# Kernel tuning notes

Measured on AMD Instinct MI355X. Metric: run time of the kernel, lower is better.

Reference implementation:

```python
import math
import jax, jax.numpy as jnp
from jax import lax
import numpy as np

D_MODEL = 1024
BATCH = 4
SEQ = 8192
DEPTH = 2
DEC_BATCH = 32
DEC_SEQ = 1
PAST_LEN = 16384

D_MIX = D_MODEL
POOL_WINDOWS = (2, 4, 8, 16)
N_POOL_GROUPS = len(POOL_WINDOWS)
D_POOL = D_MIX // 4
POOL_GROUP = D_POOL // N_POOL_GROUPS
POOL_BUF = max(POOL_WINDOWS) - 1

HEAD_DIM = 64
N_ATT_HEADS = (D_MIX // 4) // HEAD_DIM
D_ATT = N_ATT_HEADS * HEAD_DIM
DILATED = ((128, 1), (512, 4), (2048, 16))
ATT_WIN = max(w for w, _ in DILATED)
ATT_BLOCK = 128
ROPE_THETA = 10000.0

D_SSM = D_MIX - D_POOL - D_ATT
SSM_HEAD_DIM = 64
N_SSM_HEADS = D_SSM // SSM_HEAD_DIM
SSM_STATE = 128
SSM_GROUPS = 2
CONV_WIDTH = 4
SSM_CHUNK = 128
D_CONV = D_SSM + 2 * SSM_GROUPS * SSM_STATE
D_IN_PROJ = D_POOL + 3 * D_ATT + D_SSM + D_CONV + N_SSM_HEADS

D_FF = ((8 * D_MODEL // 3 + 127) // 128) * 128
RMS_EPS = 1e-6


def rms_norm(x, g):
    xf = x.astype(jnp.float32)
    y = xf * lax.rsqrt(jnp.mean(xf * xf, -1, keepdims=True) + RMS_EPS)
    return (y * g.astype(jnp.float32)).astype(x.dtype)


def swiglu(x, w_gate, w_up, w_down):
    return jnp.matmul(jax.nn.silu(jnp.matmul(x, w_gate)) * jnp.matmul(x, w_up), w_down)


def rope(x, pos):
    half = x.shape[-1] // 2
    inv = ROPE_THETA ** (-jnp.arange(half, dtype=jnp.float32) / half)
    ang = pos.astype(jnp.float32)[:, None] * inv[None]
    cos = jnp.cos(ang)[None, :, None, :]
    sin = jnp.sin(ang)[None, :, None, :]
    x1, x2 = x[..., :half], x[..., half:]
    return jnp.concatenate([x1 * cos - x2 * sin, x2 * cos + x1 * sin], -1)


def split_proj(proj):
    cuts = np.cumsum([D_POOL, D_ATT, D_ATT, D_ATT, D_SSM, D_CONV]).tolist()
    return jnp.split(proj, cuts, axis=-1)


def pool_mix(u, pos, pool_w, pool_scale):
    n, L, _ = u.shape
    pad = max(POOL_WINDOWS)
    cs = jnp.pad(jnp.cumsum(u, axis=1), ((0, 0), (pad, 0), (0, 0)))
    means = []
    for g, w in enumerate(POOL_WINDOWS):
        c = cs[:, :, g * POOL_GROUP:(g + 1) * POOL_GROUP]
        s = c[:, pad:pad + L] - c[:, pad - w:pad - w + L]
        cnt = jnp.minimum(w, pos + 1).astype(jnp.float32)
        means.append(s / cnt[None, :, None])
    d = jnp.stack(means, 2) - u.reshape(n, L, N_POOL_GROUPS, POOL_GROUP)
    y = jnp.einsum('nlgc,gcd->nlgd', d, pool_w).reshape(n, L, D_POOL)
    return y * pool_scale


def dilated_branch_prompt(q, k, v, dil, n_back):
    b, S, h, e = q.shape
    L = S // dil
    nb = -(-L // ATT_BLOCK)
    Lp = nb * ATT_BLOCK

    def to_res(t):
        return jnp.pad(t.reshape(b, L, dil, h, e), ((0, 0), (0, Lp - L), (0, 0), (0, 0), (0, 0)))

    def band(t):
        tp = jnp.pad(t, ((0, 0), (ATT_BLOCK, 0), (0, 0), (0, 0), (0, 0)))
        prev = tp[:, :Lp].reshape(b, nb, ATT_BLOCK, dil, h, e)
        cur = t.reshape(b, nb, ATT_BLOCK, dil, h, e)
        return jnp.concatenate([prev, cur], 2)

    qb = to_res(q).reshape(b, nb, ATT_BLOCK, dil, h, e)
    kb, vb = band(to_res(k)), band(to_res(v))
    s = jnp.einsum('bnqrhe,bnkrhe->bnrhqk', qb, kb) / math.sqrt(e)
    i = jnp.arange(ATT_BLOCK)[:, None]
    j = jnp.arange(2 * ATT_BLOCK)[None]
    dist = ATT_BLOCK + i - j
    blk = jnp.arange(nb)[:, None, None]
    valid = (dist >= 0) & (dist <= n_back) & ((blk > 0) | (j >= ATT_BLOCK))
    s = jnp.where(valid[None, :, None, None], s, -jnp.inf)
    m = jnp.max(s, -1, keepdims=True)
    p = jnp.exp(s - m)
    l = jnp.sum(p, -1, keepdims=True)
    o = jnp.einsum('bnrhqk,bnkrhe->bnqrhe', p / l, vb)
    lse = jnp.transpose((m + jnp.log(l))[..., 0], (0, 1, 4, 2, 3))
    o = o.reshape(b, Lp, dil, h, e)[:, :L].reshape(b, S, h, e)
    lse = lse.reshape(b, Lp, dil, h)[:, :L].reshape(b, S, h)
    return o, lse


def dilated_branch_sample(q, kc, vc, dil, n_back, lb):
    T, e = q.shape[1], q.shape[-1]
    idx = lb + jnp.arange(T)[:, None] - dil * jnp.arange(n_back + 1)[None]
    valid = idx >= 0
    idx = jnp.maximum(idx, 0)
    kg, vg = kc[:, idx], vc[:, idx]
    s = jnp.einsum('nthe,ntjhe->nthj', q, kg) / math.sqrt(e)
    s = jnp.where(valid[None, :, None, :], s, -jnp.inf)
    m = jnp.max(s, -1, keepdims=True)
    p = jnp.exp(s - m)
    l = jnp.sum(p, -1, keepdims=True)
    o = jnp.einsum('nthj,ntjhe->nthe', p / l, vg)
    return o, (m + jnp.log(l))[..., 0]


def combine_by_denominator(outs, lses):
    wts = jax.nn.softmax(jnp.stack(lses, 0), axis=0)
    return jnp.einsum('gnth,gnthe->nthe', wts, jnp.stack(outs, 0))


def causal_conv(u, w, bias):
    L = u.shape[1] - (CONV_WIDTH - 1)
    return sum(u[:, t:t + L] * w[t] for t in range(CONV_WIDTH)) + bias


def split_ssm(u):
    n, L, _ = u.shape
    gn = SSM_GROUPS * SSM_STATE
    xs = u[..., :D_SSM].reshape(n, L, N_SSM_HEADS, SSM_HEAD_DIM)
    bm = u[..., D_SSM:D_SSM + gn].reshape(n, L, SSM_GROUPS, SSM_STATE)
    cm = u[..., D_SSM + gn:].reshape(n, L, SSM_GROUPS, SSM_STATE)
    return xs, bm, cm


def ssd_chunked(x, dt, a, bm, cm):
    b, S, H, P = x.shape
    G, N = bm.shape[2], bm.shape[3]
    J = H // G
    Q = SSM_CHUNK
    nc = S // Q
    xc = x.reshape(b, nc, Q, G, J, P)
    dtc = dt.reshape(b, nc, Q, G, J)
    bc = bm.reshape(b, nc, Q, G, N)
    cc = cm.reshape(b, nc, Q, G, N)
    acs = jnp.cumsum(dtc * a.reshape(G, J), axis=2)
    diff = acs[:, :, :, None] - acs[:, :, None]
    causal = jnp.tril(jnp.ones((Q, Q), bool))
    decay = jnp.exp(jnp.where(causal[:, :, None, None], diff, -jnp.inf))
    cb = jnp.einsum('bclgn,bcsgn->bclsg', cc, bc)
    mat = cb[..., None] * decay * dtc[:, :, None]
    y_diag = jnp.einsum('bclsgj,bcsgjp->bclgjp', mat, xc)
    decay_end = jnp.exp(acs[:, :, -1:] - acs)
    states = jnp.einsum('bclgn,bclgj,bclgjp->bcgjpn', bc, decay_end * dtc, xc)
    chunk_decay = jnp.exp(acs[:, :, -1])

    def step(h, inp):
        st, dec = inp
        return dec[..., None, None] * h + st, h

    h0 = jnp.zeros((b, G, J, P, N), x.dtype)
    h_last, h_prev = lax.scan(step, h0, (jnp.moveaxis(states, 1, 0), jnp.moveaxis(chunk_decay, 1, 0)))
    h_prev = jnp.moveaxis(h_prev, 0, 1)
    y_off = jnp.einsum('bclgn,bcgjpn,bclgj->bclgjp', cc, h_prev, jnp.exp(acs))
    return (y_diag + y_off).reshape(b, S, H, P), h_last.reshape(b, H, P, N)


def ssd_recurrent(x, dt, a, bm, cm, h0):
    J = x.shape[2] // bm.shape[2]
    bh = jnp.repeat(bm, J, axis=2)
    ch = jnp.repeat(cm, J, axis=2)

    def step(h, inp):
        xt, dtt, bt, ct = inp
        h = jnp.exp(dtt * a)[..., None, None] * h + (dtt[..., None] * xt)[..., None] * bt[:, :, None, :]
        return h, jnp.einsum('nhpk,nhk->nhp', h, ct)

    h_last, ys = lax.scan(step, h0, tuple(jnp.moveaxis(t, 1, 0) for t in (x, dt, bh, ch)))
    return jnp.moveaxis(ys, 0, 1), h_last


def ssm_gate_norm(y, xs, z, d_skip, ssm_norm):
    n, L = xs.shape[:2]
    y = (y + d_skip[:, None] * xs).reshape(n, L, D_SSM) * jax.nn.silu(z)
    yg = y.reshape(n, L, SSM_GROUPS, D_SSM // SSM_GROUPS)
    yg = yg * lax.rsqrt(jnp.mean(yg * yg, -1, keepdims=True) + RMS_EPS)
    return yg.reshape(n, L, D_SSM) * ssm_norm


def mixer_prompt(hn, w_in, pool_w, pool_scale, conv_w, conv_b, dt_bias, a_log, d_skip, ssm_norm, w_out):
    n, L, _ = hn.shape
    xa, q, k, v, z, xbc, dtr = split_proj(jnp.matmul(hn, w_in).astype(jnp.float32))
    pos = jnp.arange(L)
    ya = pool_mix(xa, pos, pool_w, pool_scale)
    q = rope(q.reshape(n, L, N_ATT_HEADS, HEAD_DIM), pos)
    k = rope(k.reshape(n, L, N_ATT_HEADS, HEAD_DIM), pos)
    v = v.reshape(n, L, N_ATT_HEADS, HEAD_DIM)
    outs, lses = [], []
    for win, dil in DILATED:
        o, lse = dilated_branch_prompt(q, k, v, dil, win // dil)
        outs.append(o)
        lses.append(lse)
    yb = combine_by_denominator(outs, lses).reshape(n, L, D_ATT)
    u = jax.nn.silu(causal_conv(jnp.pad(xbc, ((0, 0), (CONV_WIDTH - 1, 0), (0, 0))), conv_w, conv_b))
    xs, bm, cm = split_ssm(u)
    dt = jax.nn.softplus(dtr + dt_bias)
    y, h_last = ssd_chunked(xs, dt, -jnp.exp(a_log.astype(jnp.float32)), bm, cm)
    yc = ssm_gate_norm(y, xs, z, d_skip, ssm_norm)
    out = jnp.matmul(jnp.concatenate([ya, yb, yc], -1).astype(hn.dtype), w_out)
    wb = min(ATT_WIN, L)
    return out, (xa[:, -POOL_BUF:], k[:, -wb:], v[:, -wb:], xbc[:, -(CONV_WIDTH - 1):], h_last)


def mixer_sample(hn, c_pool, c_k, c_v, s_conv, s_ssm, w_in, pool_w, pool_scale, conv_w, conv_b,
                 dt_bias, a_log, d_skip, ssm_norm, w_out):
    n, T, _ = hn.shape
    f32 = jnp.float32
    xa, q, k, v, z, xbc, dtr = split_proj(jnp.matmul(hn, w_in).astype(f32))
    pos = PAST_LEN + jnp.arange(T)
    xa_cat = jnp.concatenate([c_pool.astype(f32), xa], 1)
    pos_cat = PAST_LEN - POOL_BUF + jnp.arange(POOL_BUF + T)
    ya = pool_mix(xa_cat, pos_cat, pool_w, pool_scale)[:, POOL_BUF:]
    q = rope(q.reshape(n, T, N_ATT_HEADS, HEAD_DIM), pos)
    k = rope(k.reshape(n, T, N_ATT_HEADS, HEAD_DIM), pos)
    v = v.reshape(n, T, N_ATT_HEADS, HEAD_DIM)
    lb = c_k.shape[1]
    kc = jnp.concatenate([c_k.astype(f32), k], 1)
    vc = jnp.concatenate([c_v.astype(f32), v], 1)
    outs, lses = [], []
    for win, dil in DILATED:
        o, lse = dilated_branch_sample(q, kc, vc, dil, win // dil, lb)
        outs.append(o)
        lses.append(lse)
    yb = combine_by_denominator(outs, lses).reshape(n, T, D_ATT)
# ... rest of the reference not shown
```

## Files before the change

### kernel.hip

```cpp
#include <hip/hip_runtime.h>
#include <hip/hip_cooperative_groups.h>
#include <cstdio>
#include <cstdint>
namespace cg = cooperative_groups;

typedef unsigned short bf16_t;
typedef short bf16x8 __attribute__((ext_vector_type(8)));
typedef float f32x4 __attribute__((ext_vector_type(4)));

#define NT 512
constexpr int MP = 32768;
constexpr int MS = 32;
constexpr int MTOK = MP + MS;
constexpr int MPAD = 33024;
constexpr int DM = 1024, DFF = 2816, NPROJ = 2560, WINLD = 2568;
constexpr float EPS = 1e-6f;

constexpr size_t SZ_WGU = 5632ull * 1024 * 2, SZ_WD = 1024ull * 2816 * 2, SZ_WIN = 2560ull * 1024 * 2, SZ_WOUT = 1024ull * 1024 * 2;
constexpr size_t OFF_WGU1 = 0, OFF_WD1 = OFF_WGU1 + SZ_WGU, OFF_WIN = OFF_WD1 + SZ_WD, OFF_WOUT = OFF_WIN + SZ_WIN,
                 OFF_WGU2 = OFF_WOUT + SZ_WOUT, OFF_WD2 = OFF_WGU2 + SZ_WGU, LAYER_W = OFF_WD2 + SZ_WD;
constexpr size_t WS_XB = 2 * LAYER_W;
constexpr size_t WS_HB = WS_XB + (size_t)MPAD * 1024 * 2;
constexpr size_t WS_CAT = WS_HB + (size_t)MPAD * 2816 * 2;
constexpr size_t WS_OG = WS_CAT + (size_t)MPAD * 1024 * 2;
// ... 310 lines not shown
        for (int ai = 0; ai < 2; ++ai)
#pragma unroll
            for (int m = 0; m < 4; ++m) rs[ai][m] = rsl[ai * 128 + wr * 64 + m * 16 + fr];
#pragma unroll
        for (int ai = 0; ai < 2; ++ai)
#pragma unroll
            for (int m = 0; m < 4; ++m) {
                const int row = brow + ai * 128 + wr * 64 + m * 16 + fr;
#pragma unroll
                for (int bj = 0; bj < 2; ++bj) {
                    const f32x4 a0 = acc[ai][bj][m][0] * rs[ai][m], a1 = acc[ai][bj][m][1] * rs[ai][m];
                    uint4 o; o.x = pk2(a0[0], a0[1]); o.y = pk2(a0[2], a0[3]); o.z = pk2(a1[0], a1[1]); o.w = pk2(a1[2], a1[3]);
                    *(uint4*)(P + (size_t)row * ld + bcol + bj * 128 + wc * 32 + fq * 8) = o;
                }
            }
    }
};

template <int NB, bool RS, int NKS, class Fin>
__device__ __forceinline__ void skinny_task(const bf16_t* __restrict__ A, int lda, const bf16_t* __restrict__ Bt, int K, int brow0, int brow1, const bf16_t* Xs, const Fin& fin) {
    SMEM_DECL;
    float* red = (float*)smem;
    float* rsd = red + 8 * NB * 2 * 64 * 4;
    const int tid = otid(), lane = tid & 63, w = tid >> 6, fr = lane & 15, fq = lane >> 4;
    const int kw = K >> 3;
    f32x4 acc[NB][2];
#pragma unroll
    for (int nb = 0; nb < NB; ++nb) { acc[nb][0] = (f32x4){0.f, 0.f, 0.f, 0.f}; acc[nb][1] = (f32x4){0.f, 0.f, 0.f, 0.f}; }
    __syncthreads();
    float rsv[4];
    if (RS) {
#pragma unroll
        for (int rr = 0; rr < 4; ++rr) {
            const bf16_t* xr = Xs + (size_t)(w * 4 + rr) * DM;
            float ss = 0.f;
#pragma unroll
            for (int i = 0; i < 2; ++i) { const uint4 v = *(const uint4*)(xr + i * 512 + lane * 8);
                ss += lo16(v.x) * lo16(v.x) + hi16(v.x) * hi16(v.x) + lo16(v.y) * lo16(v.y) + hi16(v.y) * hi16(v.y) + lo16(v.z) * lo16(v.z) + hi16(v.z) * hi16(v.z) + lo16(v.w) * lo16(v.w) + hi16(v.w) * hi16(v.w); }
            rsv[rr] = ss;
        }
    }
    {
        bf16x8 a0[NKS], a1[NKS], b0[NKS], b1[NKS];
#pragma unroll
        for (int ks = 0; ks < NKS; ++ks) {
            const int k0 = w * kw + ks * 32 + fq * 8;
            a0[ks] = *(const bf16x8*)(A + (size_t)fr * lda + k0); a1[ks] = *(const bf16x8*)(A + (size_t)(16 + fr) * lda + k0);
// ... 73 lines not shown
            wdt[e] = h < 8 ? f2bf(p->in[I_WIN][((size_t)L * 1024 + k) * WINLD + 2560 + h] * p->in[I_MIXN][L * 1024 + k]) : (bf16_t)0; }
    }
    __syncthreads();
}

__device__ void cache_copy_phase(KP p) {
    constexpr unsigned per = 2047u * 256u / 4u;
    constexpr unsigned total = 128u * per;
    const unsigned stride = gridDim.x * NT;
    const float* ck = p->in[I_CK]; const float* cv = p->in[I_CV]; float* out = p->out;
#define CC_IDX(j) unsigned i##j = ib + (j) * stride; i##j = i##j < total ? i##j : total - 1u; \
    const unsigned seg##j = i##j / per, e##j = i##j % per, kv##j = seg##j >> 6, ln##j = seg##j & 63u; \
    const float4* s##j = (const float4*)((kv##j ? cv : ck) + (size_t)ln##j * 2048 * 256 + 256) + e##j; \
    float4* d##j = (float4*)(out + (kv##j ? O_VS : O_KS) + (size_t)ln##j * 2048 * 256) + e##j;
    for (unsigned ib = blockIdx.x * NT + otid(); ib < total; ib += 8u * stride) {
        CC_IDX(0) CC_IDX(1) CC_IDX(2) CC_IDX(3) CC_IDX(4) CC_IDX(5) CC_IDX(6) CC_IDX(7)
        const float4 v0 = *s0, v1 = *s1, v2 = *s2, v3 = *s3, v4 = *s4, v5 = *s5, v6 = *s6, v7 = *s7;
        *d0 = v0; *d1 = v1; *d2 = v2; *d3 = v3; *d4 = v4; *d5 = v5; *d6 = v6; *d7 = v7;
    }
#undef CC_IDX
}

__device__ void copy_phase(KP p, bf16_t* XB, float* PART) {
    const int lane = otid() & 63, wave = otid() >> 6;
    const int nw = gridDim.x * 8;
    for (int row0 = blockIdx.x * 8 + wave; row0 < MTOK; row0 += 4 * nw) {
        float4 v[4][4];
#pragma unroll
        for (int r = 0; r < 4; ++r) {
            int row = row0 + r * nw; row = row < MTOK ? row : MTOK - 1;
            const float* src = row < MP ? p->in[I_XP] + (size_t)row * DM : p->in[I_XS] + (size_t)(row - MP) * DM;
#pragma unroll
            for (int i = 0; i < 4; ++i) v[r][i] = *(const float4*)(src + i * 256 + lane * 4);
        }
#pragma unroll
        for (int r = 0; r < 4; ++r) {
            int row = row0 + r * nw; row = row < MTOK ? row : MTOK - 1;
            float ss = 0.f;
#pragma unroll
            for (int i = 0; i < 4; ++i) ss += v[r][i].x * v[r][i].x + v[r][i].y * v[r][i].y + v[r][i].z * v[r][i].z + v[r][i].w * v[r][i].w;
            ss = wave_sum(ss);
#pragma unroll
            for (int i = 0; i < 4; ++i) { uint2 o; o.x = pk2(v[r][i].x, v[r][i].y); o.y = pk2(v[r][i].z, v[r][i].w); *(uint2*)(XB + (size_t)row * DM + i * 256 + lane * 4) = o; }
            if (row < MP && lane < 16) PART[(size_t)row * 16 + lane] = lane == 0 ? ss : 0.f;
        }
    }
}
__device__ void final_phase(KP p, const bf16_t* XB, float* Y) {
    const int lane = otid() & 63, wave = otid() >> 6;
    const int nw = gridDim.x * 8;
    float4 gv[4];
#pragma unroll
    for (int i = 0; i < 4; ++i) gv[i] = *(const float4*)(p->in[I_FINN] + i * 256 + lane * 4);
    for (int row0 = blockIdx.x * 8 + wave; row0 < MTOK; row0 += 4 * nw) {
        uint2 u[4][4];
#pragma unroll
        for (int r = 0; r < 4; ++r) {
            int row = row0 + r * nw; row = row < MTOK ? row : MTOK - 1;
#pragma unroll
            for (int i = 0; i < 4; ++i) u[r][i] = *(const uint2*)(XB + (size_t)row * DM + i * 256 + lane * 4);
        }
#pragma unroll
        for (int r = 0; r < 4; ++r) {
            int row = row0 + r * nw; row = row < MTOK ? row : MTOK - 1;
            float4 v[4]; float ss = 0.f;
#pragma unroll
            for (int i = 0; i < 4; ++i) { v[i] = make_float4(lo16(u[r][i].x), hi16(u[r][i].x), lo16(u[r][i].y), hi16(u[r][i].y)); ss += v[i].x * v[i].x + v[i].y * v[i].y + v[i].z * v[i].z + v[i].w * v[i].w; }
            ss = wave_sum(ss);
            const float rstd = rsqrtf(ss * (1.f / 1024.f) + EPS);
#pragma unroll
            for (int i = 0; i < 4; ++i) { float4 o; o.x = v[i].x * rstd * gv[i].x; o.y = v[i].y * rstd * gv[i].y; o.z = v[i].z * rstd * gv[i].z; o.w = v[i].w * rstd * gv[i].w;
                *(float4*)(Y + (size_t)row * DM + i * 256 + lane * 4) = o; }
        }
    }
}

__device__ void prep_phase(KP p, int L, bf16_t* PROJ, bf16_t* U, bf16_t* CAT, const bf16_t* XB, const float* PART, float* DT) {
    SMEM_DECL;
    float* PW = (float*)smem; float* XA = PW + 16384; float* Dm = XA + 31 * 256; float* CS = Dm + 4096; float* INV = CS + 1024; float* DTP = INV + 32;
    const int tid = otid(), lane = tid & 63, w = tid >> 6, fr = lane & 15, fq = lane >> 4;
    __syncthreads();
    bf16_t* PWT = (bf16_t*)PW;
    bf16_t* DmB = (bf16_t*)Dm;
    for (int i = tid; i < 16384; i += NT) { const int gg = i >> 12, c = (i >> 6) & 63, dd = i & 63; PWT[(gg * 64 + 32 * (dd >> 5) + 16 * ((dd >> 2) & 1) + 4 * ((dd >> 3) & 3) + (dd & 3)) * 72 + c] = f2bf(p->in[I_POOLW][L * 16384 + i]); }
    if (tid < 32) INV[tid] = rope_inv(tid);
    __syncthreads();
    float* out = p->out;
    const bf16_t* wdt = (const bf16_t*)(p->ws + WS_WDT) + (size_t)L * 16 * 1024;
    const int tiles_per = 8 * ((256 + gridDim.x - 1) / gridDim.x);
    for (int tile = blockIdx.x * tiles_per; tile < 2048 && tile < (blockIdx.x + 1) * tiles_per; ++tile) {
        const int token0 = tile * 16, b = token0 >> 13, t0 = token0 & 8191;
        bf16x8 da[4], db[4];
#pragma unroll
        for (int ks = 0; ks < 4; ++ks) { const int k0 = w * 128 + ks * 32 + fq * 8;
            da[ks] = *(const bf16x8*)(XB + (size_t)(token0 + fr) * DM + k0); db[ks] = *(const bf16x8*)(wdt + fr * 1024 + k0); }
        uint4 xav[2];
#pragma unroll
        for (int it = 0; it < 2; ++it) { const int id = tid + it * NT, rr = id >> 5, ch = id & 31, t = t0 - 15 + rr;
            xav[it] = zero4();
            if (id < 992 && t >= 0) xav[it] = *(const uint4*)(PROJ + (size_t)(b * 8192 + t) * NPROJ + ch * 8); }
        const int r_tk = tid >> 5, r_rest = tid & 31, r_qk = r_rest >> 4, r_h = (r_rest >> 2) & 3, r_i0 = (r_rest & 3) * 8;
        bf16_t* rbase = PROJ + (size_t)(token0 + r_tk) * NPROJ + 256 + r_qk * 256 + r_h * 64 + r_i0;
        const uint4 rxa = *(const uint4*)rbase, rxb = *(const uint4*)(rbase + 32);
        uint4 vld = zero4();
        if (t0 >= 6144) vld = *(const uint4*)(PROJ + (size_t)(token0 + (tid >> 5)) * NPROJ + 768 + (tid & 31) * 8);
        const int q4 = tid >> 7, c0 = (tid & 127) * 8;
        uint4 xr[7];
#pragma unroll
        for (int rr = 0; rr < 7; ++rr) { const int tt = t0 + q4 * 4 - 3 + rr;
            xr[rr] = zero4();
            if (tt >= 0) xr[rr] = *(const uint4*)(PROJ + (size_t)(b * 8192 + tt) * NPROJ + 1536 + c0); }
        {
// ... 170 lines not shown
        if (qk == 1) { float* ks = out + O_KS + (((size_t)ln * 2048 + 2047) * 4 + h) * 64; ks[i] = r1; ks[i + 32] = r2; }
        out[O_VS + ((size_t)ln * 2048 + 2047) * 256 + tid] = bf2f(PROJ[row * NPROJ + 768 + tid]);
    }
    for (int c = tid; c < 1024; c += NT) {
        const float* sc = p->in[I_SCONV] + (size_t)ln * 3 * 1024;
        const float* cw = p->in[I_CONVW] + (size_t)L * 4 * 1024;
        const float xnew = bf2f(PROJ[row * NPROJ + 1536 + c]);
        const float s0 = sc[c], s1 = sc[1024 + c], s2 = sc[2048 + c];
        const float acc = p->in[I_CONVB][L * 1024 + c] + s0 * cw[c] + s1 * cw[1024 + c] + s2 * cw[2048 + c] + xnew * cw[3072 + c];
        U[row * DM + c] = f2bf(silu(acc));
        float* cs = out + O_CONVS + (size_t)ln * 3 * 1024;
        cs[c] = s1; cs[1024 + c] = s2; cs[2048 + c] = xnew;
    }
    __syncthreads();
}

struct AttnPf { uint4 k[4], v[4]; bf16x8 q[2]; };
__device__ __forceinline__ void attn_decode(int a, int& b, int& h, int& br, int& dsh, int& r, int& n) {
    const int bh = a / 192, rem = a % 192, idx = rem & 63; br = rem >> 6;
    b = bh >> 2; h = bh & 3; dsh = br * 2; const int nb = 64 >> dsh; r = idx / nb; n = idx % nb;
}
__device__ __forceinline__ void attn_load(int a, const bf16_t* PROJ, int tid, AttnPf& pf) {
    int b, h, br, dsh, r, n; attn_decode(a, b, h, br, dsh, r, n);
    const int lane = tid & 63, w = tid >> 6, fr = lane & 15, fq = lane >> 4;
#pragma unroll
    for (int it = 0; it < 4; ++it) {
        const int id = tid + it * NT, rowk = id >> 3, ch = id & 7, lk = (n - 1) * 128 + rowk;
        pf.k[it] = zero4();
        if (lk >= 0) pf.k[it] = *(const uint4*)(PROJ + (size_t)(b * 8192 + (lk << dsh) + r) * NPROJ + 512 + h * 64 + ch * 8);
    }
#pragma unroll
    for (int it = 0; it < 4; ++it) {
        const int id = tid + it * NT, key = id & 255, ch = id >> 8, lk = (n - 1) * 128 + key;
        pf.v[it] = zero4();
        if (lk >= 0) pf.v[it] = *(const uint4*)(PROJ + (size_t)(b * 8192 + (lk << dsh) + r) * NPROJ + 768 + h * 64 + ch * 8);
    }
    const int qi = 16 * w + fr, lq = n * 128 + qi;
    const size_t tq = (size_t)b * 8192 + ((size_t)lq << dsh) + r;
#pragma unroll
    for (int ks = 0; ks < 2; ++ks) pf.q[ks] = *(const bf16x8*)(PROJ + tq * NPROJ + 256 + h * 64 + ks * 32 + fq * 8);
}
__device__ void attn_items(int a0, int astep, const bf16_t* PROJ, bf16_t* OG, float* LSE) {
    SMEM_DECL;
    bf16_t* Ks = (bf16_t*)smem;
    bf16_t* Vt = (bf16_t*)(smem + 272 * 144);
    const int tid = otid(), lane = tid & 63, w = tid >> 6, fr = lane & 15, fq = lane >> 4;
    AttnPf pf;
    if (a0 < 3072) attn_load(a0, PROJ, tid, pf);
#pragma unroll 1
    for (int a = a0; a < 3072; a += astep) {
        int b, h, br, dsh, r, n; attn_decode(a, b, h, br, dsh, r, n);
        LDS_BARRIER();
#pragma unroll
        for (int it = 0; it < 4; ++it) { const int id = tid + it * NT, rowk = id >> 3, ch = id & 7; *(uint4*)(Ks + rowk * 72 + ch * 8) = pf.k[it]; }
        if (tid < 128) { const uint4 z = zero4(); *(uint4*)(Ks + (256 + (tid >> 3)) * 72 + (tid & 7) * 8) = z; }
#pragma unroll
        for (int it = 0; it < 4; ++it) {
            const int id = tid + it * NT, key = id & 255, ch = id >> 8; const uint4 v = pf.v[it];
            bf16_t* d = Vt + (32 * (ch >> 2) + 4 * (ch & 3)) * 280 + key;
            d[0] = (bf16_t)(v.x & 0xffff); d[280] = (bf16_t)(v.x >> 16); d[560] = (bf16_t)(v.y & 0xffff); d[840] = (bf16_t)(v.y >> 16);
            d[16 * 280] = (bf16_t)(v.z & 0xffff); d[17 * 280] = (bf16_t)(v.z >> 16); d[18 * 280] = (bf16_t)(v.w & 0xffff); d[19 * 280] = (bf16_t)(v.w >> 16);
        }
        { const int d = tid >> 3, kk = (tid & 7) * 2; *(unsigned*)(Vt + d * 280 + 256 + kk) = 0u; }
        const bf16x8 qf0 = pf.q[0], qf1 = pf.q[1];
        if (a + astep < 3072) attn_load(a + astep, PROJ, tid, pf);
        LDS_BARRIER();
        const int qi = 16 * w + fr, lq = n * 128 + qi;
        const size_t tq = (size_t)b * 8192 + ((size_t)lq << dsh) + r;
        f32x4 s[10];
// ... 56 lines not shown
        const int id = tid + it * NT, tk = id >> 5, ch = id & 31, h = ch >> 3;
        const size_t token = (size_t)item * 64 + tk;
        l0[it] = LSE[token * 4 + h]; l1[it] = LSE[((size_t)MP + token) * 4 + h]; l2[it] = LSE[(2ull * MP + token) * 4 + h];
        a[it] = *(const uint4*)(OG + token * 256 + ch * 8); bb[it] = *(const uint4*)(OG + ((size_t)MP + token) * 256 + ch * 8);
        c[it] = *(const uint4*)(OG + (2ull * MP + token) * 256 + ch * 8);
    }
#pragma unroll
    for (int it = 0; it < 4; ++it) {
        const int id = tid + it * NT, tk = id >> 5, ch = id & 31;
        const size_t token = (size_t)item * 64 + tk;
        const float m = fmaxf(l0[it], fmaxf(l1[it], l2[it]));
        float w0 = __expf(l0[it] - m), w1 = __expf(l1[it] - m), w2 = __expf(l2[it] - m);
        const float inv = 1.f / (w0 + w1 + w2); w0 *= inv; w1 *= inv; w2 *= inv;
        uint4 o;
        o.x = pk2(w0 * lo16(a[it].x) + w1 * lo16(bb[it].x) + w2 * lo16(c[it].x), w0 * hi16(a[it].x) + w1 * hi16(bb[it].x) + w2 * hi16(c[it].x));
        o.y = pk2(w0 * lo16(a[it].y) + w1 * lo16(bb[it].y) + w2 * lo16(c[it].y), w0 * hi16(a[it].y) + w1 * hi16(bb[it].y) + w2 * hi16(c[it].y));
        o.z = pk2(w0 * lo16(a[it].z) + w1 * lo16(bb[it].z) + w2 * lo16(c[it].z), w0 * hi16(a[it].z) + w1 * hi16(bb[it].z) + w2 * hi16(c[it].z));
        o.w = pk2(w0 * lo16(a[it].w) + w1 * lo16(bb[it].w) + w2 * lo16(c[it].w), w0 * hi16(a[it].w) + w1 * hi16(bb[it].w) + w2 * hi16(c[it].w));
        *(uint4*)(CAT + token * DM + 256 + ch * 8) = o;
    }
}

__device__ __forceinline__ void ssd_acs(KP p, int L, int g, int token0, const float* DT, float* acs, float* dts) {
    const int lane = otid() & 63, w = otid() >> 6;
    if (w < 4) {
        const int h = g * 4 + w; const float a = -__expf(p->in[I_ALOG][L * 8 + h]);
        const float d0 = DT[(size_t)(token0 + 2 * lane) * 8 + h], d1 = DT[(size_t)(token0 + 2 * lane + 1) * 8 + h];
        const float v0 = d0 * a, v1 = d1 * a, sum = v0 + v1; float inc = sum;
#pragma unroll
        for (int off = 1; off < 64; off <<= 1) { const float t = __shfl_up(inc, off); if (lane >= off) inc += t; }
        const float exc = inc - sum;
        acs[w * 128 + 2 * lane] = exc + v0; acs[w * 128 + 2 * lane + 1] = exc + v0 + v1;
        dts[w * 128 + 2 * lane] = d0; dts[w * 128 + 2 * lane + 1] = d1;
    }
}

__device__ void s1_item(KP p, int L, int item, const bf16_t* U, const float* DT, float* ST, float* DEC) {
    SMEM_DECL;
    bf16_t* BT = (bf16_t*)smem;
    bf16_t* XWT = (bf16_t*)(smem + 34816);
    float* acs = (float*)(smem + 104448);
    float* dts = (float*)(smem + 106496);
    const int tid = otid(), lane = tid & 63, w = tid >> 6, fr = lane & 15, fq = lane >> 4;
    const int cb = item >> 1, g = item & 1, token0 = cb * 128;
    __syncthreads();
    ssd_acs(p, L, g, token0, DT, acs, dts);
    __syncthreads();
    { const int j = tid >> 7, l = tid & 127; const float wv = __expf(acs[j * 128 + 127] - acs[j * 128 + l]) * dts[j * 128 + l];
      if (tid < 4) DEC[cb * 8 + g * 4 + tid] = __expf(acs[tid * 128 + 127]);
      __syncthreads();
      dts[j * 128 + l] = wv; }
    __syncthreads();
#pragma unroll
    for (int it = 0; it < 4; ++it) {
        const int id = tid + it * NT, l = id & 127, ch = id >> 7;
        const uint4 v = *(const uint4*)(U + (size_t)(token0 + l) * DM + 512 + g * 128 + ch * 8);
        bf16_t* d = BT + (ch * 8) * 136 + l;
        d[0] = (bf16_t)(v.x & 0xffff); d[136] = (bf16_t)(v.x >> 16); d[272] = (bf16_t)(v.y & 0xffff); d[408] = (bf16_t)(v.y >> 16);
        d[544] = (bf16_t)(v.z & 0xffff); d[680] = (bf16_t)(v.z >> 16); d[816] = (bf16_t)(v.w & 0xffff); d[952] = (bf16_t)(v.w >> 16);
    }
#pragma unroll
    for (int it = 0; it < 8; ++it) {
        const int id = tid + it * NT, l = id & 127, ch = id >> 7, j = ch >> 3;
        const uint4 v = *(const uint4*)(U + (size_t)(token0 + l) * DM + g * 256 + ch * 8);
        const float wv = dts[j * 128 + l];
        bf16_t* d = XWT + (ch * 8) * 136 + l;
// ... 33 lines not shown
        float2 hr = {0.f, 0.f};
        float* base = ST + ((size_t)((b * 64) * 8 + h) * 64 + pp) * 128 + n;
        const float* dbase = DEC + (b * 64) * 8 + h;
#pragma unroll 1
        for (int c0 = 0; c0 < 64; c0 += 16) {
            float2 t[16]; float d[16];
#pragma unroll
            for (int j = 0; j < 16; ++j) { t[j] = *(const float2*)(base + (size_t)(c0 + j) * 65536); d[j] = dbase[(c0 + j) * 8]; }
#pragma unroll
            for (int j = 0; j < 16; ++j) { *(float2*)(base + (size_t)(c0 + j) * 65536) = hr; hr.x = d[j] * hr.x + t[j].x; hr.y = d[j] * hr.y + t[j].y; }
        }
        *(float2*)(p->out + O_SSMP + (((size_t)(L * 4 + b) * 8 + h) * 64 + pp) * 128 + n) = hr;
    }
}

__device__ void s3_item(KP p, int L, int item, const bf16_t* U, const bf16_t* PROJ, const float* DT, const float* ST, bf16_t* CAT) {
    SMEM_DECL;
    bf16_t* Cs = (bf16_t*)smem;
    bf16_t* Bs = (bf16_t*)(smem + 34816);
    bf16_t* XT = (bf16_t*)(smem + 69632);
    bf16_t* Hp = (bf16_t*)(smem + 87040);
    float* acs = (float*)(smem + 104448);
    float* dts = (float*)(smem + 106496);
    const int tid = otid(), lane = tid & 63, w = tid >> 6, fr = lane & 15, fq = lane >> 4;
    const int cb = item >> 1, g = item & 1, token0 = cb * 128;
    const int l = 16 * w + fr;
    const size_t token = (size_t)token0 + l;
    uint4 xt[2]; float4 hp[4]; uint4 xv[2], zv[2];
#define S3_LOAD(hh) do { \
        _Pragma("unroll") for (int it = 0; it < 2; ++it) { const int id = tid + it * NT, s_ = id & 127, ch = id >> 7; \
            xt[it] = *(const uint4*)(U + (size_t)(token0 + s_) * DM + (hh) * 64 + ch * 8); } \
        _Pragma("unroll") for (int it = 0; it < 4; ++it) { const int id = tid + it * NT, pp = id >> 5, c4 = id & 31; \
            hp[it] = *(const float4*)(ST + ((size_t)(cb * 8 + (hh)) * 64 + pp) * 128 + c4 * 4); } \
        _Pragma("unroll") for (int a2 = 0; a2 < 2; ++a2) { const int ch = (hh) * 64 + 32 * a2 + fq * 8; \
            xv[a2] = *(const uint4*)(U + token * DM + ch); zv[a2] = *(const uint4*)(PROJ + token * NPROJ + 1024 + ch); } } while (0)
    LDS_BARRIER();
    S3_LOAD(g * 4);
    ssd_acs(p, L, g, token0, DT, acs, dts);
#pragma unroll
    for (int it = 0; it < 4; ++it) {
        const int id = tid + it * NT, ll = id >> 4, ch = id & 15;
        *(uint4*)(Cs + ll * 136 + ch * 8) = *(const uint4*)(U + (size_t)(token0 + ll) * DM + 768 + g * 128 + ch * 8);
        *(uint4*)(Bs + ll * 136 + ch * 8) = *(const uint4*)(U + (size_t)(token0 + ll) * DM + 512 + g * 128 + ch * 8);
    }
    LDS_BARRIER();
    f32x4 cbv[8];
#pragma unroll
// ... 81 lines not shown
    {
        uint4 vv[4][2];
#pragma unroll
        for (int j = 0; j < 4; ++j)
#pragma unroll
            for (int a2 = 0; a2 < 2; ++a2) vv[j][a2] = *(const uint4*)(CAT + token * DM + 512 + (g * 4 + j) * 64 + 32 * a2 + fq * 8);
#pragma unroll
        for (int j = 0; j < 4; ++j)
#pragma unroll
            for (int a2 = 0; a2 < 2; ++a2) {
                const int ch = (g * 4 + j) * 64 + 32 * a2 + fq * 8;
                const float4 n0 = *(const float4*)(p->in[I_SSMN] + L * 512 + ch), n1 = *(const float4*)(p->in[I_SSMN] + L * 512 + ch + 4);
                const uint4 v = vv[j][a2];
                uint4 o; o.x = pk2(lo16(v.x) * rstd * n0.x, hi16(v.x) * rstd * n0.y); o.y = pk2(lo16(v.y) * rstd * n0.z, hi16(v.y) * rstd * n0.w);
                o.z = pk2(lo16(v.z) * rstd * n1.x, hi16(v.z) * rstd * n1.y); o.w = pk2(lo16(v.w) * rstd * n1.z, hi16(v.w) * rstd * n1.w);
                *(uint4*)(CAT + token * DM + 512 + ch) = o;
            }
    }
}

__device__ void sample_attn_item(KP p, int L, int item, const bf16_t* PROJ, bf16_t* CAT) {
    SMEM_DECL;
    float* qs = (float*)smem; float* kn = qs + 64; float* vn = kn + 64; float* sc = vn + 64; float* red = sc + 512; float* part = red + 32;
    const int tid = otid(), lane = tid & 63, w = tid >> 6;
    const int n = item >> 2, h = item & 3;
    const size_t row = MP + n; const int ln = L * 32 + n;
    __syncthreads();
    if (tid < 64) { qs[tid] = bf2f(PROJ[row * NPROJ + 256 + h * 64 + tid]); kn[tid] = bf2f(PROJ[row * NPROJ + 512 + h * 64 + tid]); vn[tid] = bf2f(PROJ[row * NPROJ + 768 + h * 64 + tid]); }
    __syncthreads();
    const float* ck = p->in[I_CK] + (size_t)ln * 2048 * 256 + h * 64;
    const float* cv = p->in[I_CV] + (size_t)ln * 2048 * 256 + h * 64;
    float s = -INFINITY;
    if (tid < 387) {
        const int gg = tid / 129, j = tid % 129;
        s = 0.f;
        if (j == 0) { for (int d = 0; d < 64; ++d) s += qs[d] * kn[d]; }
        else { const float* kr = ck + (size_t)(2048 - (j << (2 * gg))) * 256;
#pragma unroll
            for (int d = 0; d < 64; d += 4) { const float4 kv = *(const float4*)(kr + d); s += qs[d] * kv.x + qs[d + 1] * kv.y + qs[d + 2] * kv.z + qs[d + 3] * kv.w; } }
    }
    const float wm = wave_max(s);
    if (lane == 0) red[w] = wm;
    __syncthreads();
    float mx = red[0];
#pragma unroll
    for (int i = 1; i < 8; ++i) mx = fmaxf(mx, red[i]);
    const float pv = (tid < 387) ? __expf(s - mx) : 0.f;
// ... 14 lines not shown
            for (int i = 0; i < 7; ++i) {
                const int e = w + 8 * (k0 + i);
                pp[i] = 0.f; vv[i] = 0.f;
                if (e < 387) { const int gg = e / 129, j = e % 129; pp[i] = sc[e];
                    vv[i] = (j == 0) ? vn[d] : cv[(size_t)(2048 - (j << (2 * gg))) * 256 + d]; }
            }
#pragma unroll
            for (int i = 0; i < 7; ++i) o += pp[i] * vv[i];
        }
        part[w * 64 + d] = o;
    }
    __syncthreads();
    if (tid < 64) {
        float o = 0.f;
#pragma unroll
        for (int i = 0; i < 8; ++i) o += part[i * 64 + tid];
        CAT[row * DM + 256 + h * 64 + tid] = f2bf(o / tot);
    }
}

__device__ void sample_ssd_item(KP p, int L, int n, const bf16_t* PROJ, const bf16_t* U, const float* DT, bf16_t* CAT) {
    SMEM_DECL;
    float* us = (float*)smem; float* zs = us + 1024; float* ys = zs + 512; float* red = ys + 512;
    const int tid = otid(), lane = tid & 63, w = tid >> 6;
    const size_t row = MP + n; const int ln = L * 32 + n;
    __syncthreads();
    for (int i = tid; i < 1024; i += NT) us[i] = bf2f(U[row * DM + i]);
    zs[tid] = bf2f(PROJ[row * NPROJ + 1024 + tid]);
    __syncthreads();
    {
        const int h = w, g = h >> 2;
        const float dt = DT[row * 8 + h], a = -__expf(p->in[I_ALOG][L * 8 + h]), dec = __expf(dt * a);
        const float B0 = us[512 + g * 128 + 2 * lane], B1 = us[512 + g * 128 + 2 * lane + 1], C0 = us[768 + g * 128 + 2 * lane], C1 = us[768 + g * 128 + 2 * lane + 1];
        const float* h0 = p->in[I_SSSM] + ((size_t)ln * 8 + h) * 64 * 128;
        float* hs = p->out + O_SSMS + ((size_t)ln * 8 + h) * 64 * 128;
#pragma unroll 1
        for (int r0 = 0; r0 < 64; r0 += 16) {
            float2 hv[16];
#pragma unroll
            for (int i = 0; i < 16; ++i) hv[i] = *(const float2*)(h0 + (r0 + i) * 128 + 2 * lane);
#pragma unroll
            for (int i = 0; i < 16; ++i) {
                const int rr = r0 + i;
                const float x = us[h * 64 + rr];
                float2 hn; hn.x = dec * hv[i].x + dt * x * B0; hn.y = dec * hv[i].y + dt * x * B1;
                *(float2*)(hs + rr * 128 + 2 * lane) = hn;
                const float part = wave_sum(hn.x * C0 + hn.y * C1);
// ... 59 lines not shown
        const unsigned gen = old / nloc;
        if (old + 1u == (gen + 1u) * nloc) {
            __builtin_amdgcn_fence(__ATOMIC_RELEASE, "agent");
            asm volatile("s_waitcnt vmcnt(0)" ::: "memory");
            const unsigned og = xb_add(&bar[XB_TOP], 1u);
            const unsigned tg = og / nx;
            if (og + 1u == (tg + 1u) * nx) xb_add(&bar[XB_TOPGEN], 1u);
            else XB_SPIN(xb_ld(&bar[XB_TOPGEN]) == tg, bar);
            __builtin_amdgcn_fence(__ATOMIC_ACQUIRE, "agent");
            xb_add(&bar[XB_XGEN(b.x)], 1u);
            asm volatile("s_waitcnt vmcnt(0)" ::: "memory");
        } else {
            XB_SPIN(xb_ld(&bar[XB_XGEN(b.x)]) == gen, bar);
            __builtin_amdgcn_fence(__ATOMIC_ACQUIRE, "agent");
            asm volatile("s_waitcnt vmcnt(0)" ::: "memory");
        }
    }
    __syncthreads();
}

#ifndef PHMASK
#define PHMASK 0xFFFFF
#endif
constexpr int PH_PER_LAYER = 9, NPHASE = 1 + 2 * PH_PER_LAYER + 1;

__global__ void __launch_bounds__(NT, 2) mega(Params pv, int ph_lo, int ph_hi) {
    cg::grid_group grid = cg::this_grid();
    XcdBarrier xb;
    {
        SMEM_DECL;
        volatile LAS unsigned* st = (volatile LAS unsigned*)((LAS unsigned char*)smem + 131072);
        if (__builtin_amdgcn_workitem_id_x() < 4) st[__builtin_amdgcn_workitem_id_x()] = 0u;
        __syncthreads();
        xb = xcd_barrier_post((unsigned*)(pv.ws + WS_BAR), st);
    }
    for (int ph = ph_lo; ph < ph_hi; ++ph) {
        if (ph == ph_lo + 1) grid.sync();
        else if (ph > ph_lo) xcd_barrier(xb);
        KP p = opaque_kp();
        unsigned char* ws = p->ws;
        bf16_t* XB = (bf16_t*)(ws + WS_XB); bf16_t* Ub = (bf16_t*)p->out;
        bf16_t* HB = (bf16_t*)(ws + WS_HB); bf16_t* PROJ = HB;
        bf16_t* CAT = (bf16_t*)(ws + WS_CAT);
        bf16_t* OG = (bf16_t*)(ws + WS_OG);
        float* LSE = (float*)(ws + WS_LSE);
        float* ST = (float*)(ws + WS_ST);
        float* DEC = (float*)(ws + WS_DEC);
        float* DT = (float*)(ws + WS_DT);
        float* X = p->out;
        float* PART = (float*)(ws + WS_PART);
        if (ph == 0) {
            weights_phase(p);
            cache_copy_phase(p);
            copy_phase(p, XB, PART);
            continue;
        }
        if (ph == NPHASE - 1) { final_phase(p, XB, X); continue; }
        const int L = (ph - 1) / PH_PER_LAYER, q = (ph - 1) % PH_PER_LAYER;
        unsigned char* wb = ws + (size_t)L * LAYER_W;
        const bf16_t* XBs = XB + (size_t)MP * DM; const bf16_t* Xs = XBs;
#ifndef REPMASK
#define REPMASK 0
#endif
        for (int rep = 0; rep < 1 + ((REPMASK >> q) & 1); ++rep)
        switch (q) {
        case 0: case 7: { EpiGU e{HB, PART}; const bf16_t* W = (const bf16_t*)(wb + (q == 0 ? OFF_WGU1 : OFF_WGU2)); gemm_phase_cont(XB, W, 1024, MP / 256, 22, e);
            for (int t = blockIdx.x; t < 176; t += gridDim.x) { const int c0 = t * 16, r0 = (c0 >> 7) * 256 + (c0 & 127); FinGU f{HB, c0}; skinny_task<2, true, 4>(XBs, DM, W, 1024, r0, r0 + 128, Xs, f); } } break;
        case 1: case 8: { EpiRes e{XB, PART, 0.5f}; const bf16_t* W = (const bf16_t*)(wb + (q == 1 ? OFF_WD1 : OFF_WD2)); gemm_phase_cont(HB, W, 2816, MP / 256, 4, e);
            for (int t = blockIdx.x; t < 64; t += gridDim.x) { FinRes f{XB, 0.5f, t * 16}; skinny_task<1, false, 11>(HB + (size_t)MP * DFF, DFF, W, 2816, t * 16, 0, nullptr, f); } } break;
        case 2: { EpiProj e{PROJ, NPROJ, PART}; const bf16_t* W = (const bf16_t*)(wb + OFF_WIN); gemm_phase_cont(XB, W, 1024, MP / 256, 10, e);
            for (int t = blockIdx.x; t < 160; t += gridDim.x) { FinProj f{PROJ, t * 16}; skinny_task<1, true, 4>(XBs, DM, W, 1024, t * 16, 0, Xs, f); } } break;
        case 3:
            prep_phase(p, L, PROJ, Ub, CAT, XB, PART, DT);
            for (int it = blockIdx.x; it < MS; it += gridDim.x) prep_sample_item(p, L, it, PROJ, Ub, CAT, XB, DT);
            {
                asm volatile("s_waitcnt vmcnt(0)" ::: "memory");
                __syncthreads();
                __builtin_amdgcn_fence(__ATOMIC_ACQUIRE, "agent");
                const int cpb = (256 + gridDim.x - 1) / gridDim.x;
                for (int cbk = blockIdx.x * cpb; cbk < 256 && cbk < (blockIdx.x + 1) * cpb; ++cbk) {
                    s1_item(p, L, cbk * 2, Ub, DT, ST, DEC);
                    s1_item(p, L, cbk * 2 + 1, Ub, DT, ST, DEC);
                }
            }
            break;
        case 4:
            {
                int it = blockIdx.x;
                for (; it < 160; it += gridDim.x) {
                    if (it < 128) sample_attn_item(p, L, it, PROJ, CAT);
                    else sample_ssd_item(p, L, it - 128, PROJ, Ub, DT, CAT);
                }
                attn_items(it - 160, gridDim.x, PROJ, OG, LSE);
            }
            scan_phase(p, L, ST, DEC);
            break;
        case 5:
            for (int it = blockIdx.x; it < 1024; it += gridDim.x) {
                if (it < 512) s3_item(p, L, it, Ub, PROJ, DT, ST, CAT);
                else combine_item(it - 512, OG, LSE, CAT);
            }
            break;
        case 6: { EpiRes e{XB, PART, 1.0f}; const bf16_t* W = (const bf16_t*)(wb + OFF_WOUT); gemm_phase_cont(CAT, W, 1024, MP / 256, 4, e);
            for (int t = blockIdx.x; t < 64; t += gridDim.x) { FinRes f{XB, 1.0f, t * 16}; skinny_task<1, false, 4>(CAT + (size_t)MP * DM, DM, W, 1024, t * 16, 0, nullptr, f); } } break;
        }
    }
}

constexpr int LDS_BYTES = 131072 + 64 + 4096 + 2048;

extern "C" void kernel_launch(void* const* d_in, const int* in_sizes, int n_in, void* d_out, int out_size, void* d_ws, size_t ws_size, hipStream_t stream) {
    static int grid = 0;
    if (grid == 0) {
        if (n_in != 27 || (size_t)out_size != O_END || ws_size < WS_END) {
            fprintf(stderr, "kernel_launch: unexpected shapes n_in %d out %d ws %zu (need %zu)\n", n_in, out_size, ws_size, (size_t)WS_END); grid = -1; return; }
        int dev = 0, cus = 0, per_cu = 0;
        hipGetDevice(&dev);
        hipDeviceGetAttribute(&cus, hipDeviceAttributeMultiprocessorCount, dev);
        if (hipFuncSetAttribute((const void*)mega, hipFuncAttributeMaxDynamicSharedMemorySize, LDS_BYTES) != hipSuccess) { fprintf(stderr, "hipFuncSetAttribute failed\n"); grid = -1; return; }
        hipOccupancyMaxActiveBlocksPerMultiprocessor(&per_cu, (const void*)mega, NT, LDS_BYTES);
        if (per_cu < 1) { fprintf(stderr, "occupancy query says %d blocks/CU\n", per_cu); per_cu = 1; }
        (void)hipGetLastError();
        grid = cus;
    }
    if (grid < 0) return;
    if (hipMemsetAsync((char*)d_ws + WS_BAR, 0, 16384, stream) != hipSuccess) { fprintf(stderr, "memset failed\n"); return; }
// ... 9 lines not shown
```

Before: 3.607 ms.

## Move SSD chunk-state work into attention phase and split scan into own phase

```diff
diff --git a/kernel.hip b/kernel.hip
--- a/kernel.hip
+++ b/kernel.hip
@@ -356,7 +356,7 @@
     SMEM_DECL;
     float* red = (float*)smem;
     float* rsd = red + 8 * NB * 2 * 64 * 4;
-    const int tid = otid(), lane = tid & 63, w = tid >> 6, fr = lane & 15, fq = lane >> 4;
+    const int tid = otid(), lane = tid & 63, w = __builtin_amdgcn_readfirstlane(tid >> 6), fr = lane & 15, fq = lane >> 4;
     const int kw = K >> 3;
     f32x4 acc[NB][2];
 #pragma unroll
@@ -476,7 +476,7 @@
 }
 
 __device__ void copy_phase(KP p, bf16_t* XB, float* PART) {
-    const int lane = otid() & 63, wave = otid() >> 6;
+    const int lane = otid() & 63, wave = __builtin_amdgcn_readfirstlane(otid() >> 6);
     const int nw = gridDim.x * 8;
     for (int row0 = blockIdx.x * 8 + wave; row0 < MTOK; row0 += 4 * nw) {
         float4 v[4][4];
@@ -501,7 +501,7 @@
     }
 }
 __device__ void final_phase(KP p, const bf16_t* XB, float* Y) {
-    const int lane = otid() & 63, wave = otid() >> 6;
+    const int lane = otid() & 63, wave = __builtin_amdgcn_readfirstlane(otid() >> 6);
     const int nw = gridDim.x * 8;
     float4 gv[4];
 #pragma unroll
@@ -532,7 +532,7 @@
 __device__ void prep_phase(KP p, int L, bf16_t* PROJ, bf16_t* U, bf16_t* CAT, const bf16_t* XB, const float* PART, float* DT) {
     SMEM_DECL;
     float* PW = (float*)smem; float* XA = PW + 16384; float* Dm = XA + 31 * 256; float* CS = Dm + 4096; float* INV = CS + 1024; float* DTP = INV + 32;
-    const int tid = otid(), lane = tid & 63, w = tid >> 6, fr = lane & 15, fq = lane >> 4;
+    const int tid = otid(), lane = tid & 63, w = __builtin_amdgcn_readfirstlane(tid >> 6), fr = lane & 15, fq = lane >> 4;
     __syncthreads();
     bf16_t* PWT = (bf16_t*)PW;
     bf16_t* DmB = (bf16_t*)Dm;
@@ -541,7 +541,7 @@
     __syncthreads();
     float* out = p->out;
     const bf16_t* wdt = (const bf16_t*)(p->ws + WS_WDT) + (size_t)L * 16 * 1024;
-    const int tiles_per = 8 * ((256 + gridDim.x - 1) / gridDim.x);
+    const int tiles_per = (2048 + gridDim.x - 1) / gridDim.x;
     for (int tile = blockIdx.x * tiles_per; tile < 2048 && tile < (blockIdx.x + 1) * tiles_per; ++tile) {
         const int token0 = tile * 16, b = token0 >> 13, t0 = token0 & 8191;
         bf16x8 da[4], db[4];
@@ -758,7 +758,7 @@
 }
 __device__ __forceinline__ void attn_load(int a, const bf16_t* PROJ, int tid, AttnPf& pf) {
     int b, h, br, dsh, r, n; attn_decode(a, b, h, br, dsh, r, n);
-    const int lane = tid & 63, w = tid >> 6, fr = lane & 15, fq = lane >> 4;
+    const int lane = tid & 63, w = __builtin_amdgcn_readfirstlane(tid >> 6), fr = lane & 15, fq = lane >> 4;
 #pragma unroll
     for (int it = 0; it < 4; ++it) {
         const int id = tid + it * NT, rowk = id >> 3, ch = id & 7, lk = (n - 1) * 128 + rowk;
@@ -780,7 +780,7 @@
     SMEM_DECL;
     bf16_t* Ks = (bf16_t*)smem;
     bf16_t* Vt = (bf16_t*)(smem + 272 * 144);
-    const int tid = otid(), lane = tid & 63, w = tid >> 6, fr = lane & 15, fq = lane >> 4;
+    const int tid = otid(), lane = tid & 63, w = __builtin_amdgcn_readfirstlane(tid >> 6), fr = lane & 15, fq = lane >> 4;
     AttnPf pf;
     if (a0 < 3072) attn_load(a0, PROJ, tid, pf);
 #pragma unroll 1
@@ -883,7 +883,7 @@
 }
 
 __device__ __forceinline__ void ssd_acs(KP p, int L, int g, int token0, const float* DT, float* acs, float* dts) {
-    const int lane = otid() & 63, w = otid() >> 6;
+    const int lane = otid() & 63, w = __builtin_amdgcn_readfirstlane(otid() >> 6);
     if (w < 4) {
         const int h = g * 4 + w; const float a = -__expf(p->in[I_ALOG][L * 8 + h]);
         const float d0 = DT[(size_t)(token0 + 2 * lane) * 8 + h], d1 = DT[(size_t)(token0 + 2 * lane + 1) * 8 + h];
@@ -902,7 +902,7 @@
     bf16_t* XWT = (bf16_t*)(smem + 34816);
     float* acs = (float*)(smem + 104448);
     float* dts = (float*)(smem + 106496);
-    const int tid = otid(), lane = tid & 63, w = tid >> 6, fr = lane & 15, fq = lane >> 4;
+    const int tid = otid(), lane = tid & 63, w = __builtin_amdgcn_readfirstlane(tid >> 6), fr = lane & 15, fq = lane >> 4;
     const int cb = item >> 1, g = item & 1, token0 = cb * 128;
     __syncthreads();
     ssd_acs(p, L, g, token0, DT, acs, dts);
@@ -982,7 +982,7 @@
     bf16_t* Hp = (bf16_t*)(smem + 87040);
     float* acs = (float*)(smem + 104448);
     float* dts = (float*)(smem + 106496);
-    const int tid = otid(), lane = tid & 63, w = tid >> 6, fr = lane & 15, fq = lane >> 4;
+    const int tid = otid(), lane = tid & 63, w = __builtin_amdgcn_readfirstlane(tid >> 6), fr = lane & 15, fq = lane >> 4;
     const int cb = item >> 1, g = item & 1, token0 = cb * 128;
     const int l = 16 * w + fr;
     const size_t token = (size_t)token0 + l;
@@ -1110,7 +1110,7 @@
 __device__ void sample_attn_item(KP p, int L, int item, const bf16_t* PROJ, bf16_t* CAT) {
     SMEM_DECL;
     float* qs = (float*)smem; float* kn = qs + 64; float* vn = kn + 64; float* sc = vn + 64; float* red = sc + 512; float* part = red + 32;
-    const int tid = otid(), lane = tid & 63, w = tid >> 6;
+    const int tid = otid(), lane = tid & 63, w = __builtin_amdgcn_readfirstlane(tid >> 6);
     const int n = item >> 2, h = item & 3;
     const size_t row = MP + n; const int ln = L * 32 + n;
     __syncthreads();
@@ -1171,7 +1171,7 @@
 __device__ void sample_ssd_item(KP p, int L, int n, const bf16_t* PROJ, const bf16_t* U, const float* DT, bf16_t* CAT) {
     SMEM_DECL;
     float* us = (float*)smem; float* zs = us + 1024; float* ys = zs + 512; float* red = ys + 512;
-    const int tid = otid(), lane = tid & 63, w = tid >> 6;
+    const int tid = otid(), lane = tid & 63, w = __builtin_amdgcn_readfirstlane(tid >> 6);
     const size_t row = MP + n; const int ln = L * 32 + n;
     __syncthreads();
     for (int i = tid; i < 1024; i += NT) us[i] = bf2f(U[row * DM + i]);
@@ -1277,7 +1277,7 @@
 #ifndef PHMASK
 #define PHMASK 0xFFFFF
 #endif
-constexpr int PH_PER_LAYER = 9, NPHASE = 1 + 2 * PH_PER_LAYER + 1;
+constexpr int PH_PER_LAYER = 10, NPHASE = 1 + 2 * PH_PER_LAYER + 1;
 
 __global__ void __launch_bounds__(NT, 2) mega(Params pv, int ph_lo, int ph_hi) {
     cg::grid_group grid = cg::this_grid();
@@ -1319,44 +1319,35 @@
 #endif
         for (int rep = 0; rep < 1 + ((REPMASK >> q) & 1); ++rep)
         switch (q) {
-        case 0: case 7: { EpiGU e{HB, PART}; const bf16_t* W = (const bf16_t*)(wb + (q == 0 ? OFF_WGU1 : OFF_WGU2)); gemm_phase_cont(XB, W, 1024, MP / 256, 22, e);
+        case 0: case 8: { EpiGU e{HB, PART}; const bf16_t* W = (const bf16_t*)(wb + (q == 0 ? OFF_WGU1 : OFF_WGU2)); gemm_phase_cont(XB, W, 1024, MP / 256, 22, e);
             for (int t = blockIdx.x; t < 176; t += gridDim.x) { const int c0 = t * 16, r0 = (c0 >> 7) * 256 + (c0 & 127); FinGU f{HB, c0}; skinny_task<2, true, 4>(XBs, DM, W, 1024, r0, r0 + 128, Xs, f); } } break;
-        case 1: case 8: { EpiRes e{XB, PART, 0.5f}; const bf16_t* W = (const bf16_t*)(wb + (q == 1 ? OFF_WD1 : OFF_WD2)); gemm_phase_cont(HB, W, 2816, MP / 256, 4, e);
+        case 1: case 9: { EpiRes e{XB, PART, 0.5f}; const bf16_t* W = (const bf16_t*)(wb + (q == 1 ? OFF_WD1 : OFF_WD2)); gemm_phase_cont(HB, W, 2816, MP / 256, 4, e);
             for (int t = blockIdx.x; t < 64; t += gridDim.x) { FinRes f{XB, 0.5f, t * 16}; skinny_task<1, false, 11>(HB + (size_t)MP * DFF, DFF, W, 2816, t * 16, 0, nullptr, f); } } break;
         case 2: { EpiProj e{PROJ, NPROJ, PART}; const bf16_t* W = (const bf16_t*)(wb + OFF_WIN); gemm_phase_cont(XB, W, 1024, MP / 256, 10, e);
             for (int t = blockIdx.x; t < 160; t += gridDim.x) { FinProj f{PROJ, t * 16}; skinny_task<1, true, 4>(XBs, DM, W, 1024, t * 16, 0, Xs, f); } } break;
         case 3:
             prep_phase(p, L, PROJ, Ub, CAT, XB, PART, DT);
             for (int it = blockIdx.x; it < MS; it += gridDim.x) prep_sample_item(p, L, it, PROJ, Ub, CAT, XB, DT);
-            {
-                asm volatile("s_waitcnt vmcnt(0)" ::: "memory");
-                __syncthreads();
-                __builtin_amdgcn_fence(__ATOMIC_ACQUIRE, "agent");
-                const int cpb = (256 + gridDim.x - 1) / gridDim.x;
-                for (int cbk = blockIdx.x * cpb; cbk < 256 && cbk < (blockIdx.x + 1) * cpb; ++cbk) {
-                    s1_item(p, L, cbk * 2, Ub, DT, ST, DEC);
-                    s1_item(p, L, cbk * 2 + 1, Ub, DT, ST, DEC);
-                }
-            }
             break;
         case 4:
             {
                 int it = blockIdx.x;
-                for (; it < 160; it += gridDim.x) {
+                for (; it < 160 + 512; it += gridDim.x) {
                     if (it < 128) sample_attn_item(p, L, it, PROJ, CAT);
-                    else sample_ssd_item(p, L, it - 128, PROJ, Ub, DT, CAT);
+                    else if (it < 160) sample_ssd_item(p, L, it - 128, PROJ, Ub, DT, CAT);
+                    else s1_item(p, L, it - 160, Ub, DT, ST, DEC);
                 }
-                attn_items(it - 160, gridDim.x, PROJ, OG, LSE);
-            }
-            scan_phase(p, L, ST, DEC);
+                attn_items(it - 160 - 512, gridDim.x, PROJ, OG, LSE);
+            }
             break;
-        case 5:
+        case 5: scan_phase(p, L, ST, DEC); break;
+        case 6:
             for (int it = blockIdx.x; it < 1024; it += gridDim.x) {
                 if (it < 512) s3_item(p, L, it, Ub, PROJ, DT, ST, CAT);
                 else combine_item(it - 512, OG, LSE, CAT);
             }
             break;
-        case 6: { EpiRes e{XB, PART, 1.0f}; const bf16_t* W = (const bf16_t*)(wb + OFF_WOUT); gemm_phase_cont(CAT, W, 1024, MP / 256, 4, e);
+        case 7: { EpiRes e{XB, PART, 1.0f}; const bf16_t* W = (const bf16_t*)(wb + OFF_WOUT); gemm_phase_cont(CAT, W, 1024, MP / 256, 4, e);
             for (int t = blockIdx.x; t < 64; t += gridDim.x) { FinRes f{XB, 1.0f, t * 16}; skinny_task<1, false, 4>(CAT + (size_t)MP * DM, DM, W, 1024, t * 16, 0, nullptr, f); } } break;
         }
     }
```

Result: no change. 3.600 ms (-0.2%).
